# Optimization experiments

Hardware: AMD Instinct MI355X
Metric: run time of the kernel (lower is better)

The kernel has to match this reference:

```python
"""One inference step (two trunk layers) of an interleaved hybrid flow-matching backbone.

Layer i uses token mixer (i mod 2): layer 0 is 2-D neighbourhood attention over the latent grid
(learned per-head 2-D relative-position bias, latent queries also read ALL context keys in the same
softmax); layer 1 is a bidirectional real-gated linear recurrent unit (Griffin recurrent block:
GeLU gate branch, centred width-4 depthwise conv, one RG-LRU scan per direction, latent scans start
from the cached final context states). Every layer is followed by a SwiGLU FFN. Each sub-layer:
pre-RMSNorm, adaLN shift/scale from SiLU(cond) @ w_mod + b_mod, gated residual add
(cond = c for latent tokens, learned c_ctx for context tokens). One final RMSNorm.

Inputs:
  x_prompt (BATCH, SEQ, D_MODEL)          context tokens of new requests (group i)
  x_sample (DEC_BATCH, DEC_SEQ, D_MODEL)  noisy latent tokens, grid (DEC_SEQ // GRID_W) x GRID_W (group ii)
  c        (DEC_BATCH, D_MODEL)           conditioning vectors of the denoising requests
  cache_k  (DEC_BATCH, N_ATTN, PAST_LEN, N_HEADS, HEAD_DIM)  cached context keys per attention layer
  cache_v  (DEC_BATCH, N_ATTN, PAST_LEN, N_HEADS, HEAD_DIM)  cached context values per attention layer
  state_h  (DEC_BATCH, N_LRU, 2, D_LRU)   cached final context scan states (forward, backward) per LRU layer
  c_ctx    (D_MODEL,)                     learned conditioning vector of context tokens
  followed by the weights.
Returns (y_prompt, y_sample, new_cache_k, new_cache_v, new_state_h):
  y_prompt    (BATCH, SEQ, D_MODEL)
  y_sample    (DEC_BATCH, DEC_SEQ, D_MODEL)
  new_cache_k (BATCH, N_ATTN, SEQ, N_HEADS, HEAD_DIM)
  new_cache_v (BATCH, N_ATTN, SEQ, N_HEADS, HEAD_DIM)
  new_state_h (BATCH, N_LRU, 2, D_LRU)
"""
import jax, jax.numpy as jnp
from jax import lax

D_MODEL = 1024
BATCH = 16
SEQ = 256
DEPTH = 2
DEC_BATCH = 8
DEC_SEQ = 1024
PAST_LEN = 512

GRID_W = 64
N_HEADS = 16
HEAD_DIM = D_MODEL // N_HEADS
ATTN_SCALE = HEAD_DIM ** -0.5
WIN_ROWS = 8
WIN_COLS = 16
Q_BLOCK = 128
D_LRU = D_MODEL
LRU_BLOCKS = 8
LRU_BLOCK_W = D_LRU // LRU_BLOCKS
CONV_W = 4
LRU_C = 8.0
D_FF = -(-(8 * D_MODEL) // (3 * 256)) * 256
N_MOD = 6
N_ATTN = (DEPTH + 1) // 2
N_LRU = DEPTH // 2
RMS_EPS = 1e-6
NEG_INF = -1e30


def _rms_norm(x, g):
    xf = x.astype(jnp.float32)
    y = xf * lax.rsqrt(jnp.mean(xf * xf, axis=-1, keepdims=True) + RMS_EPS)
    return (y * g.astype(jnp.float32)).astype(x.dtype)


def _adaln(cond, w_mod, b_mod):
    m = jax.nn.silu(cond) @ w_mod + b_mod
    return jnp.split(m, N_MOD, axis=-1)


def _modulate(x, g, shift, scale):
    return _rms_norm(x, g) * (1 + scale[:, None, :]) + shift[:, None, :]


def _swiglu(x, w_gu, w_down):
    gate, up = jnp.split(x @ w_gu, 2, axis=-1)
    return (jax.nn.silu(gate) * up) @ w_down


def _qkv(xm, w_qkv):
    B, T, _ = xm.shape
    q, k, v = jnp.split(xm @ w_qkv, 3, axis=-1)
    shp = (B, T, N_HEADS, HEAD_DIM)
    return q.reshape(shp), k.reshape(shp), v.reshape(shp)


def _context_self_attention(q, k, v):
    B, L, H, hd = q.shape
    nb = L // Q_BLOCK
    qb = jnp.moveaxis(q.reshape(B, nb, Q_BLOCK, H, hd), 1, 0)

    def block(qblk):
        s = jnp.einsum('bqhd,bkhd->bhqk', qblk * ATTN_SCALE, k).astype(jnp.float32)
        p = jax.nn.softmax(s, axis=-1).astype(v.dtype)
        return jnp.einsum('bhqk,bkhd->bqhd', p, v)

    o = lax.map(block, qb)
    return jnp.moveaxis(o, 0, 1).reshape(B, L, H * hd)


def _neighbourhood_attention(q, k, v, ck, cv, rpb):
    B, T, H, hd = q.shape
    rows = T // GRID_W
    kh = min(WIN_ROWS, rows)
    r = jnp.arange(rows)
    row_start = jnp.clip(r - kh // 2, 0, rows - kh)
    row_idx = row_start[:, None] + jnp.arange(kh)[None, :]
    col = jnp.arange(GRID_W)
    col_start = jnp.clip(col - WIN_COLS // 2, 0, GRID_W - WIN_COLS)
    in_win = (col[None, :] >= col_start[:, None]) & (col[None, :] < col_start[:, None] + WIN_COLS)
    dr = row_idx - r[:, None] + (WIN_ROWS - 1)
    dc = jnp.clip(col[None, :] - col[:, None], -(WIN_COLS - 1), WIN_COLS - 1) + (WIN_COLS - 1)
    bias = rpb.astype(jnp.float32)[:, dr[:, None, :, None], dc[None, :, None, :]]
    bias = jnp.where(in_win[None, None, :, None, :], bias, NEG_INF)
    qg = q.reshape(B, rows, GRID_W, H, hd) * ATTN_SCALE
    kg = k.reshape(B, rows, GRID_W, H, hd)[:, row_idx]
    vg = v.reshape(B, rows, GRID_W, H, hd)[:, row_idx]
    s_lat = jnp.einsum('brqhd,brjkhd->bhrqjk', qg, kg).astype(jnp.float32) + bias[None]
    s_ctx = jnp.einsum('brqhd,bchd->bhrqc', qg, ck).astype(jnp.float32)
    n_lat = kh * GRID_W
    s = jnp.concatenate([s_lat.reshape(B, H, rows, GRID_W, n_lat), s_ctx], axis=-1)
    p = jax.nn.softmax(s, axis=-1).astype(v.dtype)
    p_lat = p[..., :n_lat].reshape(B, H, rows, GRID_W, kh, GRID_W)
    p_ctx = p[..., n_lat:]
    o = (jnp.einsum('bhrqjk,brjkhd->brqhd', p_lat, vg)
         + jnp.einsum('bhrqc,bchd->brqhd', p_ctx, cv))
    return o.reshape(B, T, H * hd)


def _centred_depthwise_conv(x, w, b):
    T = x.shape[1]
    left = CONV_W // 2
    xp = jnp.pad(x, ((0, 0), (left, CONV_W - 1 - left), (0, 0)))
    y = b
    for j in range(CONV_W):
        y = y + xp[:, j:j + T] * w[j]
    return y


def _rglru_coeffs(xc, w_a, b_a, w_i, b_i, lam):
    B, T, D = xc.shape
    xb = xc.reshape(B, T, LRU_BLOCKS, LRU_BLOCK_W)
    r = jax.nn.sigmoid(jnp.einsum('btnk,nkj->btnj', xb, w_a).reshape(B, T, D) + b_a)
    i = jax.nn.sigmoid(jnp.einsum('btnk,nkj->btnj', xb, w_i).reshape(B, T, D) + b_i)
    log_a = -LRU_C * r * jax.nn.softplus(-lam.astype(jnp.float32))
    a = jnp.exp(log_a)
    b = jnp.sqrt(-jnp.expm1(2.0 * log_a)) * (i * xc)
    return a.astype(jnp.float32), b.astype(jnp.float32)


def _linear_scan(a, b, h0, reverse):
    def step(h, ab):
        a_t, b_t = ab
        h = a_t * h + b_t
        return h, h

    h_last, hs = lax.scan(step, h0, (jnp.swapaxes(a, 0, 1), jnp.swapaxes(b, 0, 1)), reverse=reverse)
    return jnp.swapaxes(hs, 0, 1), h_last


def _lru_mixer(xm, h0, w_in, conv_w, conv_b, w_a, b_a, w_i, b_i, lam, w_out):
    gate, xr = jnp.split(xm @ w_in, 2, axis=-1)
    xc = _centred_depthwise_conv(xr, conv_w, conv_b).astype(jnp.float32)
    h0 = h0.astype(jnp.float32)
    a_f, b_f = _rglru_coeffs(xc, w_a[0], b_a[0], w_i[0], b_i[0], lam[0])
    a_b, b_b = _rglru_coeffs(xc, w_a[1], b_a[1], w_i[1], b_i[1], lam[1])
    hs_f, hT_f = _linear_scan(a_f, b_f, h0[:, 0], reverse=False)
    hs_b, hT_b = _linear_scan(a_b, b_b, h0[:, 1], reverse=True)
    y = (hs_f + hs_b).astype(xm.dtype) * jax.nn.gelu(gate)
    return y @ w_out, jnp.stack([hT_f, hT_b], axis=1)


def setup_inputs(seed: int = 0) -> dict:
    key = jax.random.key(seed)
    ks = jax.random.split(key, 32)
    f32 = jnp.float32

    def nrm(k, shape, scale):
        return jax.random.normal(k, shape, f32) * scale

    D = D_MODEL
    u = jax.random.uniform(ks[20], (N_LRU, 2, D_LRU), f32, 0.9, 0.999)
    a0 = u ** (1.0 / LRU_C)
    return {
        'x_prompt': nrm(ks[0], (BATCH, SEQ, D), 1.0),
        'x_sample': nrm(ks[1], (DEC_BATCH, DEC_SEQ, D), 1.0),
        'c': nrm(ks[2], (DEC_BATCH, D), 1.0),
        'cache_k': nrm(ks[3], (DEC_BATCH, N_ATTN, PAST_LEN, N_HEADS, HEAD_DIM), 1.0),
        'cache_v': nrm(ks[4], (DEC_BATCH, N_ATTN, PAST_LEN, N_HEADS, HEAD_DIM), 1.0),
        'state_h': nrm(ks[5], (DEC_BATCH, N_LRU, 2, D_LRU), 0.5),
        'c_ctx': nrm(ks[6], (D,), 1.0),
        'norm_g': 1.0 + nrm(ks[7], (DEPTH, 2, D), 0.02),
        'w_mod': nrm(ks[8], (DEPTH, D, N_MOD * D), 0.5 * D ** -0.5),
        'b_mod': nrm(ks[9], (DEPTH, N_MOD * D), 0.02),
        'attn_w_qkv': nrm(ks[10], (N_ATTN, D, 3 * D), D ** -0.5),
        'attn_w_o': nrm(ks[11], (N_ATTN, D, D), D ** -0.5),
        'attn_rpb': nrm(ks[12], (N_ATTN, N_HEADS, 2 * WIN_ROWS - 1, 2 * WIN_COLS - 1), 0.1),
        'lru_w_in': nrm(ks[13], (N_LRU, D, 2 * D_LRU), D ** -0.5),
        'lru_conv_w': nrm(ks[14], (N_LRU, CONV_W, D_LRU), CONV_W ** -0.5),
        'lru_conv_b': nrm(ks[15], (N_LRU, D_LRU), 0.02),
        'lru_w_a': nrm(ks[16], (N_LRU, 2, LRU_BLOCKS, LRU_BLOCK_W, LRU_BLOCK_W), LRU_BLOCK_W ** -0.5),
        'lru_b_a': nrm(ks[17], (N_LRU, 2, D_LRU), 0.02),
        'lru_w_i': nrm(ks[18], (N_LRU, 2, LRU_BLOCKS, LRU_BLOCK_W, LRU_BLOCK_W), LRU_BLOCK_W ** -0.5),
        'lru_b_i': nrm(ks[19], (N_LRU, 2, D_LRU), 0.02),
        'lru_lam': jnp.log(a0) - jnp.log1p(-a0),
        'lru_w_out': nrm(ks[21], (N_LRU, D_LRU, D), D_LRU ** -0.5),
        'ffn_w_gu': nrm(ks[22], (DEPTH, D, 2 * D_FF), D ** -0.5),
        'ffn_w_down': nrm(ks[23], (DEPTH, D_FF, D), D_FF ** -0.5),
        'final_g': 1.0 + nrm(ks[24], (D,), 0.02),
    }


def reference(x_prompt, x_sample, c, cache_k, cache_v, state_h, c_ctx, norm_g, w_mod, b_mod,
              attn_w_qkv, attn_w_o, attn_rpb, lru_w_in, lru_conv_w, lru_conv_b, lru_w_a, lru_b_a,
              lru_w_i, lru_b_i, lru_lam, lru_w_out, ffn_w_gu, ffn_w_down, final_g):
    ctx = x_prompt
    lat = x_sample
    new_k, new_v, new_h = [], [], []
    for i in range(DEPTH):
        j = i // 2
        sh1_c, sc1_c, g1_c, sh2_c, sc2_c, g2_c = _adaln(c_ctx[None, :], w_mod[i], b_mod[i])
        sh1_l, sc1_l, g1_l, sh2_l, sc2_l, g2_l = _adaln(c, w_mod[i], b_mod[i])
        xm_c = _modulate(ctx, norm_g[i, 0], sh1_c, sc1_c)
        xm_l = _modulate(lat, norm_g[i, 0], sh1_l, sc1_l)
        if i % 2 == 0:
            q_c, k_c, v_c = _qkv(xm_c, attn_w_qkv[j])
            o_c = _context_self_attention(q_c, k_c, v_c) @ attn_w_o[j]
            q_l, k_l, v_l = _qkv(xm_l, attn_w_qkv[j])
            o_l = _neighbourhood_attention(q_l, k_l, v_l, cache_k[:, j], cache_v[:, j], attn_rpb[j]) @ attn_w_o[j]
            new_k.append(k_c)
            new_v.append(v_c)
        else:
            lru_p = (lru_w_in[j], lru_conv_w[j], lru_conv_b[j], lru_w_a[j], lru_b_a[j],
                     lru_w_i[j], lru_b_i[j], lru_lam[j], lru_w_out[j])
            h0_c = jnp.zeros((ctx.shape[0], 2, D_LRU), jnp.float32)
            o_c, h_c = _lru_mixer(xm_c, h0_c, *lru_p)
            o_l, _ = _lru_mixer(xm_l, state_h[:, j], *lru_p)
            new_h.append(h_c)
        ctx = ctx + g1_c[:, None, :] * o_c
        lat = lat + g1_l[:, None, :] * o_l
        f_c = _swiglu(_modulate(ctx, norm_g[i, 1], sh2_c, sc2_c), ffn_w_gu[i], ffn_w_down[i])
        f_l = _swiglu(_modulate(lat, norm_g[i, 1], sh2_l, sc2_l), ffn_w_gu[i], ffn_w_down[i])
        ctx = ctx + g2_c[:, None, :] * f_c
        lat = lat + g2_l[:, None, :] * f_l
    y_prompt = _rms_norm(ctx, final_g)
    y_sample = _rms_norm(lat, final_g)
    return (y_prompt, y_sample, jnp.stack(new_k, axis=1), jnp.stack(new_v, axis=1), jnp.stack(new_h, axis=1))
```

## Files before the change

### kernel.hip

```cpp
#include <hip/hip_runtime.h>
#include <hip/hip_cooperative_groups.h>
#include <cstdio>
#include <cstdint>
namespace cg = cooperative_groups;

#define LAS __attribute__((address_space(3)))
typedef unsigned short bf16_t;
typedef short bf16x8 __attribute__((ext_vector_type(8)));
typedef short s16x4 __attribute__((ext_vector_type(4)));
typedef float f32x4 __attribute__((ext_vector_type(4)));
typedef float f32x2 __attribute__((ext_vector_type(2)));
typedef float f32x16 __attribute__((ext_vector_type(16)));
typedef unsigned u32x4 __attribute__((ext_vector_type(4)));
typedef unsigned u32x2 __attribute__((ext_vector_type(2)));
typedef __bf16 bf16x2_t __attribute__((ext_vector_type(2)));

constexpr int D = 1024, MC = 4096, ML = 8192, MT = MC + ML, FF = 2816, NQKV = 3072, NMOD = 6144;
constexpr float LOG2E = 1.4426950408889634f;
constexpr float RMS_EPS = 1e-6f;

constexpr size_t MiB = 1u << 20;
constexpr size_t WS_MOD = 0;
constexpr size_t WS_FCNT = 768 * 1024;
constexpr size_t WS_SSQ = 512 * 1024;
constexpr size_t WS_WQKV = 1 * MiB, WS_WO = 7 * MiB, WS_WGU = 9 * MiB, WS_WDN = 31 * MiB, WS_WIN = 42 * MiB, WS_WOUT = 46 * MiB, WS_WG = 48 * MiB;
constexpr size_t WS_CK = 49 * MiB, WS_CV = 57 * MiB;
constexpr size_t WS_PF = 49 * MiB;
constexpr size_t WS_XN = 65 * MiB;
constexpr size_t WS_Q = 89 * MiB, WS_K = 113 * MiB, WS_V = 137 * MiB;
constexpr size_t WS_H = 89 * MiB;
constexpr size_t WS_GATE = 89 * MiB, WS_XR = 113 * MiB, WS_Y = 113 * MiB;
constexpr size_t WS_XN2 = 161 * MiB;
constexpr size_t WS_PB = 137 * MiB;
constexpr size_t WS_XB = 185 * MiB;
constexpr size_t WS_HLF = 209 * MiB, WS_HLB = 161 * MiB;
constexpr size_t WS_SUMP = 250 * MiB;
constexpr size_t WS_SUME = 250 * MiB + 512 * 1024;
constexpr size_t WS_SHW = 252 * MiB;
constexpr int SHW_OFF0 = 0, SHW_OFF1 = 9 * 5632, SHW_OFF2 = 9 * 5632 + 9 * 2048;
constexpr size_t WS_END = 256 * MiB;

constexpr int LDS_BYTES = 143360;
constexpr int AB_PITCH = 1056;
constexpr int HST_OFF = 128 * AB_PITCH;

enum { I_x_prompt = 0, I_x_sample = 1, I_c = 2, I_cache_k = 3, I_cache_v = 4, I_state_h = 5, I_c_ctx = 6, I_norm_g = 7, I_w_mod = 8, I_b_mod = 9, I_w_qkv = 10, I_w_o = 11, I_rpb = 12, I_w_in = 13, I_conv_w = 14, I_conv_b = 15, I_w_a = 16, I_b_a = 17, I_w_i = 18, I_b_i = 19, I_lam = 20, I_w_out = 21, I_w_gu = 22, I_w_down = 23, I_final_g = 24, I_out = 25, I_ws = 26 };
constexpr int PTAB_OFF = LDS_BYTES - 256;
struct PT {
    LAS const unsigned long long* t;
    __device__ __forceinline__ unsigned long long raw(int i) const { const unsigned long long v = t[i]; const unsigned lo = __builtin_amdgcn_readfirstlane((unsigned)v), hi = __builtin_amdgcn_readfirstlane((unsigned)(v >> 32)); return ((unsigned long long)hi << 32) | lo; }
    __device__ __forceinline__ const float* f(int i) const { return (const float*)(const __attribute__((address_space(1))) float*)raw(i); }
    __device__ __forceinline__ float* out() const { return (float*)(__attribute__((address_space(1))) float*)raw(I_out); }
    __device__ __forceinline__ unsigned char* ws() const { return (unsigned char*)(__attribute__((address_space(1))) unsigned char*)raw(I_ws); }
};
constexpr size_t OUT_Y = 0, OUT_NK = (size_t)MT * D, OUT_NV = OUT_NK + (size_t)MC * D, OUT_NH = OUT_NV + (size_t)MC * D;
constexpr int CST_OFF = HST_OFF + 1024;
__device__ __forceinline__ int tid_l(int wv) { int l; asm volatile("v_mbcnt_lo_u32_b32 %0, -1, 0\n\tv_mbcnt_hi_u32_b32 %0, -1, %0" : "=v"(l)); return wv * 64 + l; }
__device__ __forceinline__ int bx_l() { int b = blockIdx.x; asm volatile("" : "+s"(b)); return b; }
__device__ __forceinline__ int gd_l() { int g = gridDim.x; asm volatile("" : "+s"(g)); return g; }

constexpr size_t WS_BAR = 448 * 1024;
constexpr int BARST_OFF = PTAB_OFF + 224;
#define XB_TMO      128
#define XB_XCNT(j)  (256  + 64 * (j))
#define XB_XSUB(j)  (1280 + 64 * (j))
#define XB_XGEN(j)  (2304 + 64 * (j))
#define XB_TOP      3328
#define XB_TOPGEN   3392
#define XCD_BAR_WORDS 3456
#define XB_SPIN_CAP (1u << 18)
__device__ __forceinline__ unsigned xb_ld(unsigned* p)              { return __hip_atomic_load(p, __ATOMIC_RELAXED, __HIP_MEMORY_SCOPE_AGENT); }
__device__ __forceinline__ unsigned xb_add(unsigned* p, unsigned v) { return __hip_atomic_fetch_add(p, v, __ATOMIC_RELAXED, __HIP_MEMORY_SCOPE_AGENT); }
__device__ __forceinline__ unsigned xb_xcc_id() { return (unsigned)__builtin_amdgcn_s_getreg((3 << 11) | 20) & 0xFu; }
#define XB_SPIN(cond, bar) do { unsigned _sp = 0; while (cond) { __builtin_amdgcn_s_sleep(1); \
    if ((++_sp & 255u) == 0u) { if (xb_ld(&(bar)[XB_TMO])) break; if (_sp > XB_SPIN_CAP) { atomicAdd(&(bar)[XB_TMO], 1u); break; } } } } while (0)
// ... 18 lines not shown
        volatile LAS unsigned* st = (volatile LAS unsigned*)(lds + BARST_OFF);
        const unsigned x = xb_xcc_id();
        __builtin_amdgcn_s_waitcnt(0);
        unsigned nloc = st[0], nx = st[1];
        if (nloc == 0u) { xcd_barrier_complete(bar, x, nloc, nx); st[0] = nloc; st[1] = nx; }
        const unsigned old = xb_add(&bar[XB_XSUB(x)], 1u);
        const unsigned gen = old / nloc;
        if (old + 1u == (gen + 1u) * nloc) {
            __builtin_amdgcn_fence(__ATOMIC_RELEASE, "agent");
            asm volatile("s_waitcnt vmcnt(0)" ::: "memory");
            const unsigned og = xb_add(&bar[XB_TOP], 1u);
            const unsigned tg = og / nx;
            if (og + 1u == (tg + 1u) * nx) xb_add(&bar[XB_TOPGEN], 1u);
            else XB_SPIN(xb_ld(&bar[XB_TOPGEN]) == tg, bar);
            __builtin_amdgcn_fence(__ATOMIC_ACQUIRE, "agent");
            xb_add(&bar[XB_XGEN(x)], 1u);
            asm volatile("s_waitcnt vmcnt(0)" ::: "memory");
        } else {
            XB_SPIN(xb_ld(&bar[XB_XGEN(x)]) == gen, bar);
            __builtin_amdgcn_fence(__ATOMIC_ACQUIRE, "agent");
            asm volatile("s_waitcnt vmcnt(0)" ::: "memory");
        }
    }
    __syncthreads();
}
__device__ __forceinline__ unsigned pk_bf16(float lo, float hi) { f32x2 v = {lo, hi}; bf16x2_t b = __builtin_convertvector(v, bf16x2_t); return __builtin_bit_cast(unsigned, b); }
__device__ __forceinline__ float bf_lo(unsigned u) { return __uint_as_float(u << 16); }
__device__ __forceinline__ float bf_hi(unsigned u) { return __uint_as_float(u & 0xffff0000u); }
__device__ __forceinline__ float fast_rcp(float x) { return __builtin_amdgcn_rcpf(x); }
__device__ __forceinline__ float fast_exp2(float x) { return __builtin_amdgcn_exp2f(x); }
__device__ __forceinline__ float sigmoid_f(float x) { return fast_rcp(1.f + fast_exp2(-x * LOG2E)); }
__device__ __forceinline__ float silu_f(float x) { return x * sigmoid_f(x); }
__device__ __forceinline__ float gelu_tanh_f(float x) { const float u = 0.7978845608028654f * (x + 0.044715f * x * x * x); return x * sigmoid_f(2.f * u); }
__device__ __forceinline__ float shfl_xor_l(float v, int mask, int lane) { return __int_as_float(__builtin_amdgcn_ds_bpermute((lane ^ mask) << 2, __float_as_int(v))); }
__device__ __forceinline__ float wave_sum(float v, int lane) {
#pragma unroll
    for (int o = 1; o < 64; o <<= 1) v += shfl_xor_l(v, o, lane);
    return v;
}
namespace pg8 {
#define PG8_LAS __attribute__((address_space(3)))
constexpr int BM = 256, BK = 64, HALF = 128, HTB = HALF * BK * 2  , STAGE_BYTES = 8 * HTB, NXCD = 8, WGM = 4;

__host__ __device__ __forceinline__ int lds_byte(int r, int c) { const int st = (r >> 4) * 2 + (c >> 5), rr = r & 15, cc = c & 31, ob = rr * 64 + cc * 2; return st * 1024 + (ob ^ (((ob >> 9) & 1) << 5)); }
__host__ __device__ __forceinline__ void stage_rc(int b, int& R, int& C) { const int st = b / 1024, sb = b % 1024, swz = sb ^ (((sb >> 9) & 1) << 5); R = (st >> 1) * 16 + swz / 64; C = (st & 1) * 32 + (swz % 64) / 2; }
__host__ __device__ __forceinline__ int perm32(int rho) { const int n = rho >> 4, i = rho & 15; return 8 * (i >> 2) + 4 * n + (i & 3); }

struct Unit { int pm, pn; };
struct Gemm { const bf16_t* A; const bf16_t* Bt; int M, N, K, lda, ldb, wv; };

struct StaticOrder {
    int nM, nN, nwg, G, c;
    int reps = 1;
    __host__ __device__ void init(int M, int N, int G_, int c_) { nM = M / BM; nN = N / BM; nwg = nM * nN; G = G_; c = c_; }
    __host__ __device__ bool next(int i, Unit& u) const {
        const long L = (long)(i / reps) * G + c; if (L >= nwg) return false;
        int wgid = (int)L; { const int q = nwg / NXCD, r = nwg % NXCD, xcd = wgid % NXCD, off = wgid / NXCD; wgid = (xcd < r ? xcd * (q + 1) : r * (q + 1) + (xcd - r) * q) + off; }
        const int nig = WGM * nN, gid = wgid / nig, fm = gid * WGM, gsz = (nM - fm) < WGM ? (nM - fm) : WGM;
        u.pm = fm + ((wgid % nig) % gsz); u.pn = (wgid % nig) / gsz; return true;
    }
    __device__ __forceinline__ void a_ready(const Unit&) const {}
    __device__ __forceinline__ void done(const Unit&) const {}
};


template <class Epi, class Sched, bool ALIGN_EPI = false, bool SP2 = false>
__device__ __forceinline__ void gemm_phase(PG8_LAS unsigned char* lds, const Gemm g, const Sched& S, const Epi& E) {
    int wid_ = g.wv; asm volatile("" : "+s"(wid_));
    const int tid = tid_l(wid_), wid = wid_, lane = tid & 63, wr = wid >> 2, wc = wid & 3, fr = lane & 15, fq = lane >> 4;
    const int K = g.K, nt = K / BK;
    unsigned voffA[2], voffB[2];
#pragma unroll
    for (int i = 0; i < 2; ++i) { int R, C; stage_rc(tid * 16 + i * 8192, R, C); const int Rb = Epi::PERM ? ((R & ~31) + perm32(R & 31)) : R;
        voffA[i] = (unsigned)(R * g.lda + C) * 2u; voffB[i] = (unsigned)(Rb * g.ldb + C) * 2u; }
    const size_t kstep = (size_t)(BK * 2);
    const size_t hstepA = (size_t)HALF * g.lda * 2, hstepB = (size_t)HALF * g.ldb * 2;
    const size_t tstepA = 2 * hstepA, tstepB = 2 * hstepB;
    const unsigned ldsw = (unsigned)wid * 1024u;
    const int aoff = lds_byte(wr * 64 + fr, fq * 8), boff = lds_byte(wc * 32 + fr, fq * 8);
#define PG8_SA(b, h) (((b) * 2 + (h)) * HTB)
#define PG8_SB(b, h) ((4 + (b) * 2 + (h)) * HTB)
#define PG8_STAGE(bufoff, gbase, voff) do { _Pragma("unroll") for (int _i = 0; _i < 2; ++_i) \
        __builtin_amdgcn_global_load_lds((const unsigned*)((const char*)(gbase) + (voff)[_i]), (PG8_LAS unsigned*)(lds + (bufoff) + ldsw + _i * 8192), 16, 0, 0); } while (0)
#define PG8_LDA(dst, b, h) do { _Pragma("unroll") for (int m = 0; m < 4; ++m) _Pragma("unroll") for (int k = 0; k < 2; ++k) dst[m][k] = *(const PG8_LAS bf16x8*)(lds + PG8_SA(b, h) + aoff + m * 2048 + k * 1024); } while (0)
#define PG8_LDB(dst, b, h) do { _Pragma("unroll") for (int n = 0; n < 2; ++n) _Pragma("unroll") for (int k = 0; k < 2; ++k) dst[n][k] = *(const PG8_LAS bf16x8*)(lds + PG8_SB(b, h) + boff + n * 2048 + k * 1024); } while (0)
#define PG8_MMA(ai, bj, At, Bt) do { __builtin_amdgcn_s_setprio(1); _Pragma("unroll") for (int m = 0; m < 4; ++m) _Pragma("unroll") for (int n = 0; n < 2; ++n) _Pragma("unroll") for (int k = 0; k < 2; ++k) \
        acc[ai][bj][m][n] = __builtin_amdgcn_mfma_f32_16x16x32_bf16(Bt[n][k], At[m][k], acc[ai][bj][m][n], 0, 0, 0); __builtin_amdgcn_s_setprio(0); } while (0)
#define PG8_WAIT_V(n) asm volatile("s_waitcnt vmcnt(" #n ")" ::: "memory")
#define PG8_WAIT_L(n) asm volatile("s_waitcnt lgkmcnt(" #n ")" ::: "memory")
#define PG8_BAR __builtin_amdgcn_s_barrier()
#define PG8_SCHED __builtin_amdgcn_sched_barrier(0)
    Unit cur, nxt; int ui = 0;
    if (!S.next(0, cur)) return;
    f32x4 acc[2][2][4][2];
#pragma unroll
    for (int a = 0; a < 2; ++a)
#pragma unroll
        for (int b = 0; b < 2; ++b)
#pragma unroll
            for (int m = 0; m < 4; ++m)
#pragma unroll
                for (int n = 0; n < 2; ++n) acc[a][b][m][n] = (f32x4){0.f, 0.f, 0.f, 0.f};
    bf16x8 At[4][2], B0[2][2], B1[2][2];
    const char* cA = (const char*)g.A + (size_t)cur.pm * tstepA; const char* cB = (const char*)g.Bt + (size_t)cur.pn * tstepB;
    S.a_ready(cur);
    if constexpr (SP2) {
        PG8_STAGE(PG8_SB(0, 0), cB, voffB); PG8_STAGE(PG8_SB(0, 1), cB + hstepB, voffB); PG8_STAGE(PG8_SA(0, 0), cA, voffA); PG8_STAGE(PG8_SA(0, 1), cA + hstepA, voffA);
        if (wr == 1) PG8_BAR;
// ... 27 lines not shown
            PG8_WAIT_V(8); PG8_WAIT_L(0); PG8_BAR; PG8_MMA(1, 0, At, B0); PG8_MMA(1, 1, At, B1); PG8_BAR; PG8_SCHED;
            } else {
            PG8_LDB(B0, 0, 0); PG8_SCHED; PG8_LDA(At, 0, 0); PG8_STAGE(PG8_SA(1, 1), a1 + hstepA, voffA);
            PG8_WAIT_L(8); PG8_BAR; PG8_WAIT_L(0); PG8_MMA(0, 0, At, B0); PG8_BAR; PG8_SCHED;
            PG8_LDB(B1, 0, 1); PG8_STAGE(PG8_SB(0, 0), b2, voffB);
            PG8_BAR; PG8_WAIT_L(0); PG8_MMA(0, 1, At, B1); PG8_BAR;
            PG8_LDA(At, 0, 1); PG8_STAGE(PG8_SA(0, 0), a2, voffA);
            PG8_BAR; PG8_WAIT_L(0); PG8_MMA(1, 0, At, B0); PG8_BAR; PG8_SCHED;
            PG8_STAGE(PG8_SB(0, 1), b2 + hstepB, voffB);
            PG8_WAIT_V(6); PG8_BAR; PG8_MMA(1, 1, At, B1); PG8_BAR;
            PG8_LDB(B0, 1, 0); PG8_SCHED; PG8_LDA(At, 1, 0); PG8_STAGE(PG8_SA(0, 1), a2 + hstepA, voffA);
            PG8_WAIT_L(8); PG8_BAR; PG8_WAIT_L(0); PG8_MMA(0, 0, At, B0); PG8_BAR; PG8_SCHED;
            PG8_LDB(B1, 1, 1); PG8_STAGE(PG8_SB(1, 0), b3, voffB);
            PG8_BAR; PG8_WAIT_L(0); PG8_MMA(0, 1, At, B1); PG8_BAR;
            PG8_LDA(At, 1, 1); PG8_STAGE(PG8_SA(1, 0), a3, voffA);
            PG8_BAR; PG8_WAIT_L(0); PG8_MMA(1, 0, At, B0); PG8_BAR; PG8_SCHED;
            PG8_STAGE(PG8_SB(1, 1), b3 + hstepB, voffB);
            PG8_WAIT_V(6); PG8_BAR; PG8_MMA(1, 1, At, B1); PG8_BAR;
            }
        }
        if constexpr (ALIGN_EPI) { if (wr == 0) PG8_BAR; }
        if constexpr (!Epi::AFTER_DRAIN) { E(acc, cur, wr, wc, fr, fq); S.done(cur); }
        if (!has_next) break;
#pragma unroll
        for (int a = 0; a < 2; ++a)
#pragma unroll
            for (int b = 0; b < 2; ++b)
#pragma unroll
                for (int m = 0; m < 4; ++m)
#pragma unroll
                    for (int n = 0; n < 2; ++n) acc[a][b][m][n] = (f32x4){0.f, 0.f, 0.f, 0.f};
        cur = nxt; cA = nA; cB = nB; ++ui;
        if constexpr (ALIGN_EPI) { if (wr == 1) PG8_BAR; }
    }
    PG8_WAIT_V(0);
    if constexpr (!ALIGN_EPI) { if (wr == 0) PG8_BAR; }
    PG8_BAR;
    if constexpr (Epi::AFTER_DRAIN) { E.fused(acc, cur, wr, wc, fr, fq, lds, wid, lane); S.done(cur); }
#undef PG8_SA
#undef PG8_SB
#undef PG8_STAGE
#undef PG8_LDA
#undef PG8_LDB
#undef PG8_MMA
#undef PG8_WAIT_V
#undef PG8_WAIT_L
#undef PG8_BAR
#undef PG8_SCHED
}
}

namespace pg8 {
struct OneUnit {
    __device__ bool next(int i, Unit& u) const { if (i) return false; u.pm = 0; u.pn = 0; return true; }
    __device__ __forceinline__ void a_ready(const Unit&) const {}
    __device__ __forceinline__ void done(const Unit&) const {}
};
typedef f32x4 AccT[2][2][4][2];

struct EpiQKV {
    static constexpr bool PERM = true, AFTER_DRAIN = false;
    bf16_t* Q; float* newk; float qscale;
    __device__ __forceinline__ void operator()(const AccT& acc, const Unit& u, int wr, int wc, int fr, int fq) const {
        const int t = u.pn >> 2;
        bf16_t* base = Q + (size_t)t * MT * D;
        const float sc = t == 0 ? qscale : 1.f;
        float* fo = newk + (size_t)(t - 1) * MC * D;
        const bool wf = (t != 0) && (u.pm < MC / 256);
        const int colt = (u.pn & 3) * 256 + wc * 32 + 8 * fq, row0 = u.pm * 256 + wr * 64 + fr;
#pragma unroll
        for (int ai = 0; ai < 2; ++ai)
#pragma unroll
            for (int m = 0; m < 4; ++m) {
                const size_t ro = (size_t)(row0 + ai * 128 + m * 16) * D;
#pragma unroll
                for (int bj = 0; bj < 2; ++bj) {
                    const f32x4 v0 = acc[ai][bj][m][0] * sc, v1 = acc[ai][bj][m][1] * sc;
                    u32x4 w; w.x = pk_bf16(v0[0], v0[1]); w.y = pk_bf16(v0[2], v0[3]); w.z = pk_bf16(v1[0], v1[1]); w.w = pk_bf16(v1[2], v1[3]);
                    *(u32x4*)(base + ro + colt + bj * 128) = w;
                    if (wf) { *(f32x4*)(fo + ro + colt + bj * 128) = v0; *(f32x4*)(fo + ro + colt + bj * 128 + 4) = v1; }
                }
            }
    }
};
template <bool FUSE, bool SRCF32> struct EpiResT {
    static constexpr bool PERM = true, AFTER_DRAIN = false;
    const float *xa, *xb;
    bf16_t* xres;
    const float* gate;
    bf16_t* XNo; const float* gn; const float* scv; float* ssq;
    __device__ __forceinline__ void operator()(const AccT& acc, const Unit& u, int wr, int wc, int fr, int fq) const {
        const bool isc = u.pm < MC / 256;
        const int cv = isc ? 8 : ((u.pm - MC / 256) >> 2);
        const float* src = isc ? xa : xb - (size_t)MC * D;
        const int col0 = u.pn * 256 + wc * 32 + 8 * fq, row0 = u.pm * 256 + wr * 64 + fr;
        f32x4 gv[2][2], gm[2][2];
#pragma unroll
        for (int bj = 0; bj < 2; ++bj)
#pragma unroll
            for (int n = 0; n < 2; ++n) {
                const int c = col0 + bj * 128 + n * 4;
                gv[bj][n] = *(const f32x4*)(gate + (size_t)cv * NMOD + c);
                if (FUSE) gm[bj][n] = *(const f32x4*)(gn + c) * (*(const f32x4*)(scv + (size_t)cv * NMOD + c) + 1.f);
            }
#pragma unroll
        for (int ai = 0; ai < 2; ++ai)
#pragma unroll
// ... 631 lines not shown
    const f32x4 b0 = *(const f32x4*)(cb + ch), b1 = *(const f32x4*)(cb + ch + 4);
#pragma unroll
    for (int r = 0; r < 8; ++r) {
        f32x4 y0 = b0, y1 = b1;
#pragma unroll
        for (int j = 0; j < 4; ++j) { const u32x4 xw = x[r + j];
            y0 += w0[j] * (f32x4){bf_lo(xw.x), bf_hi(xw.x), bf_lo(xw.y), bf_hi(xw.y)}; y1 += w1[j] * (f32x4){bf_lo(xw.z), bf_hi(xw.z), bf_lo(xw.w), bf_hi(xw.w)}; }
        u32x4 o; o.x = pk_bf16(y0[0], y0[1]); o.y = pk_bf16(y0[2], y0[3]); o.z = pk_bf16(y1[0], y1[1]); o.w = pk_bf16(y1[2], y1[3]);
        *(u32x4*)(XC + (size_t)(r0 + r) * D + ch) = o;
    }
    asm volatile("s_waitcnt vmcnt(0)" ::: "memory");
    __syncthreads();
}

__device__ __forceinline__ void lru_combine_phase(int wv, const unsigned char* ws, bf16_t* Y) {
    const bf16_t* HLF = (const bf16_t*)(ws + WS_HLF); const bf16_t* HLB = (const bf16_t*)(ws + WS_HLB);
    const bf16_t* PF = (const bf16_t*)(ws + WS_PF); const bf16_t* PB = (const bf16_t*)(ws + WS_PB); const bf16_t* GT = (const bf16_t*)(ws + WS_GATE);
    const float* sE = (const float*)(ws + WS_SUME); const float* sP = (const float*)(ws + WS_SUMP);
    const size_t n8 = (size_t)MT * D / 8;
#pragma unroll 2
    for (size_t i = (size_t)bx_l() * 512 + tid_l(wv), st_ = (size_t)gd_l() * 512; i < n8; i += st_) {
        const int row = (int)(i >> 7), c = (int)(i & 127) * 8;
        const size_t off = (size_t)row * D + c;
        const u32x4 hf = *(const u32x4*)(HLF + off), hb = *(const u32x4*)(HLB + off), gt = *(const u32x4*)(GT + off);
        float h[8] = {bf_lo(hf.x) + bf_lo(hb.x), bf_hi(hf.x) + bf_hi(hb.x), bf_lo(hf.y) + bf_lo(hb.y), bf_hi(hf.y) + bf_hi(hb.y),
                      bf_lo(hf.z) + bf_lo(hb.z), bf_hi(hf.z) + bf_hi(hb.z), bf_lo(hf.w) + bf_lo(hb.w), bf_hi(hf.w) + bf_hi(hb.w)};
        if (row >= MC) {
            const int q = row >> 8, ci = (q - 16) & 3, q0 = q - ci;
            const u32x4 pf = *(const u32x4*)(PF + off - (size_t)MC * D), pb = *(const u32x4*)(PB + off - (size_t)MC * D);
            f32x4 tf0 = {0.f, 0.f, 0.f, 0.f}, tf1 = tf0, tb0 = tf0, tb1 = tf0;
            for (int cc = 0; cc < ci; ++cc) { const float* e = sE + (size_t)(q0 + cc) * D + c; const float* p = sP + (size_t)(q0 + cc) * D + c;
                tf0 = *(const f32x4*)e + *(const f32x4*)p * tf0; tf1 = *(const f32x4*)(e + 4) + *(const f32x4*)(p + 4) * tf1; }
            for (int cc = 3; cc > ci; --cc) { const float* e = sE + (size_t)(48 + q0 + cc) * D + c; const float* p = sP + (size_t)(48 + q0 + cc) * D + c;
                tb0 = *(const f32x4*)e + *(const f32x4*)p * tb0; tb1 = *(const f32x4*)(e + 4) + *(const f32x4*)(p + 4) * tb1; }
            h[0] += bf_lo(pf.x) * tf0[0] + bf_lo(pb.x) * tb0[0]; h[1] += bf_hi(pf.x) * tf0[1] + bf_hi(pb.x) * tb0[1];
            h[2] += bf_lo(pf.y) * tf0[2] + bf_lo(pb.y) * tb0[2]; h[3] += bf_hi(pf.y) * tf0[3] + bf_hi(pb.y) * tb0[3];
            h[4] += bf_lo(pf.z) * tf1[0] + bf_lo(pb.z) * tb1[0]; h[5] += bf_hi(pf.z) * tf1[1] + bf_hi(pb.z) * tb1[1];
            h[6] += bf_lo(pf.w) * tf1[2] + bf_lo(pb.w) * tb1[2]; h[7] += bf_hi(pf.w) * tf1[3] + bf_hi(pb.w) * tb1[3];
        }
        u32x4 o;
        o.x = pk_bf16(h[0] * bf_lo(gt.x), h[1] * bf_hi(gt.x)); o.y = pk_bf16(h[2] * bf_lo(gt.y), h[3] * bf_hi(gt.y));
        o.z = pk_bf16(h[4] * bf_lo(gt.z), h[5] * bf_hi(gt.z)); o.w = pk_bf16(h[6] * bf_lo(gt.w), h[7] * bf_hi(gt.w));
        *(u32x4*)(Y + off) = o;
    }
}

#ifndef PG8_SP2
#define PG8_SP2 true
#endif
#ifndef PG8_ALIGN
#define PG8_ALIGN true
#endif

__device__ __forceinline__ void shw_phase(int wv, const PT pt, LAS unsigned char* lds, const bool layer1, int bx, int G) {
    const int tid = tid_l(wv), lane = tid & 63;
    unsigned char* ws = pt.ws();
    const int b1 = (G * 68) >> 8;
    const int site = !layer1 ? 0 : (bx < b1 ? 1 : 2);
    const int lb = site == 2 ? bx - b1 : bx, nb = site == 0 ? G : (site == 1 ? b1 : G - b1);
    LAS float* sl = (LAS float*)lds;
    const float* mod = (const float*)(ws + WS_MOD);
    const int l = site ? 1 : 0, chunk = (site == 1) ? 0 : 3, N = (site == 1) ? 2 * D : 2 * FF;
    const bf16_t* Wt = site == 0 ? (const bf16_t*)(ws + WS_WGU) : (site == 1 ? (const bf16_t*)(ws + WS_WIN) : (const bf16_t*)(ws + WS_WGU) + (size_t)2 * FF * D);
    float* out = (float*)(ws + WS_SHW) + (site == 0 ? SHW_OFF0 : (site == 1 ? SHW_OFF1 : SHW_OFF2));
    __syncthreads();
#pragma unroll
    for (int r = 0; r < 3; ++r) {
        float v[6];
#pragma unroll
        for (int j = 0; j < 6; ++j) { const int i = tid + 512 * (6 * r + j); v[j] = mod[((size_t)l * 9 + (i >> 10)) * NMOD + chunk * D + (i & 1023)]; }
#pragma unroll
        for (int j = 0; j < 6; ++j) sl[tid + 512 * (6 * r + j)] = v[j];
    }
    __syncthreads();
    const int step = nb * 8;
    int n = lb * 8 + wv;
    u32x2 wa[4];
    if (n < N) {
#pragma unroll
        for (int j = 0; j < 4; ++j) wa[j] = *(const u32x2*)(Wt + (size_t)n * D + 4 * lane + 256 * j);
    }
    for (; n < N; n += step) {
        u32x2 wb[4];
        const int n2 = n + step;
        if (n2 < N) {
#pragma unroll
            for (int j = 0; j < 4; ++j) wb[j] = *(const u32x2*)(Wt + (size_t)n2 * D + 4 * lane + 256 * j);
        }
        float res = 0.f;
#pragma unroll
        for (int cv = 0; cv < 9; ++cv) {
            float s = 0.f;
#pragma unroll
            for (int j = 0; j < 4; ++j) { const f32x4 v = *(const LAS f32x4*)(sl + cv * D + 4 * lane + 256 * j); s += (v[0] * bf_lo(wa[j].x) + v[1] * bf_hi(wa[j].x)) + (v[2] * bf_lo(wa[j].y) + v[3] * bf_hi(wa[j].y)); }
            s = wave_sum(s, lane);
            if (lane == cv) res = s;
        }
        if (lane < 9) out[(size_t)lane * N + n] = res;
#pragma unroll
        for (int j = 0; j < 4; ++j) wa[j] = wb[j];
    }
    __syncthreads();
}

#ifndef PHMASK
#define PHMASK 0xffff
#endif
constexpr int PHM = PHMASK;
__global__ void __launch_bounds__(512, 2) fwd_megakernel(Args a) {
    extern __shared__ __attribute__((aligned(16))) unsigned char lds_raw[];
    LAS unsigned char* lds = (LAS unsigned char*)lds_raw;
    cg::grid_group grid = cg::this_grid();
// ... 1 lines not shown
    {
        LAS unsigned long long* tw = (LAS unsigned long long*)(lds + PTAB_OFF);
        if (threadIdx.x == 0) {
            tw[0] = (unsigned long long)a.x_prompt; tw[1] = (unsigned long long)a.x_sample; tw[2] = (unsigned long long)a.c; tw[3] = (unsigned long long)a.cache_k; tw[4] = (unsigned long long)a.cache_v;
            tw[5] = (unsigned long long)a.state_h; tw[6] = (unsigned long long)a.c_ctx; tw[7] = (unsigned long long)a.norm_g; tw[8] = (unsigned long long)a.w_mod; tw[9] = (unsigned long long)a.b_mod;
            tw[10] = (unsigned long long)a.w_qkv; tw[11] = (unsigned long long)a.w_o; tw[12] = (unsigned long long)a.rpb; tw[13] = (unsigned long long)a.w_in; tw[14] = (unsigned long long)a.conv_w;
            tw[15] = (unsigned long long)a.conv_b; tw[16] = (unsigned long long)a.w_a; tw[17] = (unsigned long long)a.b_a; tw[18] = (unsigned long long)a.w_i; tw[19] = (unsigned long long)a.b_i;
            tw[20] = (unsigned long long)a.lam; tw[21] = (unsigned long long)a.w_out; tw[22] = (unsigned long long)a.w_gu; tw[23] = (unsigned long long)a.w_down; tw[24] = (unsigned long long)a.final_g;
            tw[25] = (unsigned long long)a.out; tw[26] = (unsigned long long)a.ws;
            LAS unsigned* st = (LAS unsigned*)(lds + BARST_OFF); st[0] = 0u; st[1] = 0u;
            (void)xb_add((unsigned*)(a.ws + WS_BAR) + XB_XCNT(xb_xcc_id()), 1u);
        }
        __syncthreads();
        if (a.out == nullptr) grid.sync();
    }
#define GSYNC() do { for (int rs_ = 0; rs_ < REP_SYNC; ++rs_) xcd_barrier(pt, lds, wv); } while (0)
    const PT pt{(LAS const unsigned long long*)(lds + PTAB_OFF)};
#define WSP(off) (pt.ws() + (off))
#define MODP ((float*)WSP(WS_MOD))
#define XNP ((bf16_t*)WSP(WS_XN))
#define XRES (pt.out() + OUT_Y)
#define XBP ((bf16_t*)WSP(WS_XB))
#define SSQP(i) ((float*)WSP(WS_SSQ) + (size_t)(i) * MT)

    if (PHM & 1) p0_prologue(wv, pt, lds);
    GSYNC();
    if (PHM & 2) for (int rep_ = 0; rep_ < REP_THIN; ++rep_) norm_phase(wv, pt.f(I_x_prompt), pt.f(I_x_sample), pt.f(I_norm_g), MODP, 0, XNP);
    GSYNC();
    if (PHM & 4) { pg8::Gemm g{XNP, (const bf16_t*)WSP(WS_WQKV), MT, NQKV, D, D, D, wv}; pg8::StaticOrder S; S.init(MT, NQKV, gd_l(), bx_l()); S.reps = REP_GEMM;
      pg8::EpiQKV E{(bf16_t*)WSP(WS_Q), pt.out() + OUT_NK, 0.125f * LOG2E};
      pg8::gemm_phase<pg8::EpiQKV, pg8::StaticOrder, PG8_ALIGN, PG8_SP2>(lds, g, S, E); }
    {
        const int G_ = gd_l(), c_ = bx_l(), nwg_ = (MT / 256) * (NQKV / 256), maxu_ = (nwg_ + G_ - 1) / G_, full_ = nwg_ - (maxu_ - 1) * G_;
        int rank_ = c_, n_ = G_;
        if (full_ < G_) { rank_ = c_ - full_; n_ = c_ >= full_ ? G_ - full_ : 0; }
        if (n_ > 0) { tr_items(wv, pt, lds, 16 * 96, 16 * 96 + 16 * 32 + 16 * 176 + 44 * 32, rank_ * 8 + wv, n_ * 8); cache_conv(wv, pt, rank_, n_); }
    }
    GSYNC();
    if (PHM & 8) for (int rep_ = 0; rep_ < REP_ATT; ++rep_) for (int vc = bx_l(), G_ = gd_l(); vc < 256; vc += G_) {
        const int bh = vc >> 1;
#pragma unroll 1
        for (int gi = 0; gi < 2; ++gi)
            att::unit<true>(wv, lds, bh >> 4, bh & 15, 2 * (vc & 1) + gi, (const bf16_t*)WSP(WS_Q), (const bf16_t*)WSP(WS_K), (const bf16_t*)WSP(WS_V), (const bf16_t*)WSP(WS_CK), (const bf16_t*)WSP(WS_CV), XNP, pt.f(I_rpb));
        att::unit<false>(wv, lds, vc >> 4, vc & 15, 0, (const bf16_t*)WSP(WS_Q), (const bf16_t*)WSP(WS_K), (const bf16_t*)WSP(WS_V), nullptr, nullptr, XNP, nullptr);
    }
    GSYNC();
    if (PHM & 16)
#pragma unroll 1
    for (int rp_ = REP_P4 - 1; rp_ >= 0; --rp_) { pg8::Gemm g{XNP, (const bf16_t*)WSP(WS_WO), MT, D, D, D, D, wv}; pg8::StaticOrder S; S.init(MT, D, gd_l(), bx_l());
      pg8::EpiResT<true, true> E{pt.f(I_x_prompt), pt.f(I_x_sample), XBP, MODP + 2 * D, (bf16_t*)WSP(WS_XN2), pt.f(I_norm_g) + D, MODP + 4 * D, rp_ ? (float*)WSP(WS_HLF) : SSQP(0)};
      pg8::gemm_phase<pg8::EpiResT<true, true>, pg8::StaticOrder, PG8_ALIGN, PG8_SP2>(lds, g, S, E); }
    {
        const int G_ = gd_l(), c_ = bx_l(), nwg_ = (MT / 256) * (D / 256);
        if (nwg_ < G_) { if (c_ >= nwg_) { adaln_tasks(wv, pt, lds, 1, c_ - nwg_, G_ - nwg_); shw_phase(wv, pt, lds, false, c_ - nwg_, G_ - nwg_); } }
        else { adaln_tasks(wv, pt, lds, 1, c_, G_); shw_phase(wv, pt, lds, false, c_, G_); }
    }
    GSYNC();
    if (PHM & 512) { pg8::Gemm g{(const bf16_t*)WSP(WS_XN2), (const bf16_t*)WSP(WS_WGU), MT, 2 * FF, D, D, D, wv}; pg8::StaticOrder S; S.init(MT, 2 * FF, gd_l(), bx_l()); S.reps = REP_GEMM;
      pg8::EpiSwiglu E{(bf16_t*)WSP(WS_H), SSQP(0), (const float*)WSP(WS_SHW) + SHW_OFF0};
      pg8::gemm_phase<pg8::EpiSwiglu, pg8::StaticOrder, PG8_ALIGN, PG8_SP2>(lds, g, S, E); }
    {
        const int G_ = gd_l(), c_ = bx_l(), nwg_ = (MT / 256) * (2 * FF / 256), maxu_ = (nwg_ + G_ - 1) / G_, full_ = nwg_ - (maxu_ - 1) * G_;
        int rank_ = c_, n_ = G_;
        if (full_ < G_) { rank_ = c_ - full_; n_ = c_ >= full_ ? G_ - full_ : 0; }
        if (n_ > 0) tr_items(wv, pt, lds, 16 * 96 + 16 * 32 + 16 * 176 + 44 * 32, 12288, rank_ * 8 + wv, n_ * 8);
    }
    GSYNC();
    if (PHM & 16) { pg8::Gemm g{(const bf16_t*)WSP(WS_H), (const bf16_t*)WSP(WS_WDN), MT, D, FF, FF, FF, wv}; pg8::StaticOrder S; S.init(MT, D, gd_l(), bx_l());
      pg8::EpiResT<true, false> E{nullptr, nullptr, XBP, MODP + 5 * D, XNP, pt.f(I_norm_g) + 2 * D, MODP + (size_t)9 * NMOD + 1 * D, SSQP(1)};
      pg8::gemm_phase<pg8::EpiResT<true, false>, pg8::StaticOrder, PG8_ALIGN, PG8_SP2>(lds, g, S, E); }
    {
        const int G_ = gd_l(), c_ = bx_l(), nwg_ = (MT / 256) * (D / 256);
        if (nwg_ < G_) { if (c_ >= nwg_) shw_phase(wv, pt, lds, true, c_ - nwg_, G_ - nwg_); }
        else shw_phase(wv, pt, lds, true, c_, G_);
    }
    GSYNC();
    if (PHM & 32) { pg8::Gemm g{XNP, (const bf16_t*)WSP(WS_WIN), MT, 2 * D, D, D, D, wv}; pg8::StaticOrder S; S.init(MT, 2 * D, gd_l(), bx_l()); S.reps = REP_GEMM;
      pg8::EpiWin E{(bf16_t*)WSP(WS_GATE), (bf16_t*)WSP(WS_XR), SSQP(1), (const float*)WSP(WS_SHW) + SHW_OFF1};
      pg8::gemm_phase<pg8::EpiWin, pg8::StaticOrder, PG8_ALIGN, PG8_SP2>(lds, g, S, E); }
    GSYNC();
    if (PHM & 128)
#pragma unroll 1
    for (int uu = bx_l(), G_ = gd_l(); uu < 768 * REP_LRU; uu += G_) {
        const int u = uu % 768;
        const int dir = u & 1, n = (u >> 1) & 7, q = u >> 4;
        const float* h0 = nullptr;
        if (q >= 16) { const int b = (q - 16) >> 2, ci = (q - 16) & 3; if ((dir == 0 && ci == 0) || (dir == 1 && ci == 3)) h0 = pt.f(I_state_h) + ((size_t)b * 2 + dir) * D; }
        conv_slab(wv, (const bf16_t*)WSP(WS_XR), pt.f(I_conv_w), pt.f(I_conv_b), XNP, q, n);
        pg8::Gemm g{XNP + (size_t)q * 256 * D + n * 128, (const bf16_t*)WSP(WS_WG) + (size_t)(n * 2 + dir) * 256 * 128, 256, 256, 128, D, 128, wv};
        pg8::OneUnit S;
        pg8::EpiLru E{pt.t, h0, q * 256, n * 128, dir, q};
        pg8::gemm_phase<pg8::EpiLru, pg8::OneUnit, false, false>(lds, g, S, E);
    }
    GSYNC();
    if (PHM & 256) for (int rep_ = 0; rep_ < REP_THIN; ++rep_) lru_combine_phase(wv, pt.ws(), (bf16_t*)WSP(WS_Y));
    GSYNC();
    if (PHM & 16) { pg8::Gemm g{(const bf16_t*)WSP(WS_Y), (const bf16_t*)WSP(WS_WOUT), MT, D, D, D, D, wv}; pg8::StaticOrder S; S.init(MT, D, gd_l(), bx_l());
      pg8::EpiResT<true, false> E{nullptr, nullptr, XBP, MODP + (size_t)9 * NMOD + 2 * D, XNP, pt.f(I_norm_g) + 3 * D, MODP + (size_t)9 * NMOD + 4 * D, SSQP(2)};
      pg8::gemm_phase<pg8::EpiResT<true, false>, pg8::StaticOrder, PG8_ALIGN, PG8_SP2>(lds, g, S, E); }
    GSYNC();
    if (PHM & 512) { pg8::Gemm g{XNP, (const bf16_t*)WSP(WS_WGU) + (size_t)2 * FF * D, MT, 2 * FF, D, D, D, wv}; pg8::StaticOrder S; S.init(MT, 2 * FF, gd_l(), bx_l()); S.reps = REP_GEMM;
      pg8::EpiSwiglu E{(bf16_t*)WSP(WS_H), SSQP(2), (const float*)WSP(WS_SHW) + SHW_OFF2};
      pg8::gemm_phase<pg8::EpiSwiglu, pg8::StaticOrder, PG8_ALIGN, PG8_SP2>(lds, g, S, E); }
    GSYNC();
    if (gd_l() >= (MT / 256) * (D / 256)) {
        pg8::Gemm g{(const bf16_t*)WSP(WS_H), (const bf16_t*)WSP(WS_WDN) + (size_t)D * FF, MT, D, FF, FF, FF, wv}; pg8::StaticOrder S; S.init(MT, D, gd_l(), bx_l());
        pg8::EpiResFinal E{XBP, MODP + (size_t)9 * NMOD + 5 * D, SSQP(3), (unsigned*)WSP(WS_FCNT), pt.f(I_final_g), XRES};
        pg8::gemm_phase<pg8::EpiResFinal, pg8::StaticOrder, PG8_ALIGN, PG8_SP2>(lds, g, S, E);
    } else {
        { pg8::Gemm g{(const bf16_t*)WSP(WS_H), (const bf16_t*)WSP(WS_WDN) + (size_t)D * FF, MT, D, FF, FF, FF, wv}; pg8::StaticOrder S; S.init(MT, D, gd_l(), bx_l());
          pg8::EpiResT<false, false> E{nullptr, nullptr, XBP, MODP + (size_t)9 * NMOD + 5 * D, nullptr, nullptr, nullptr, nullptr};
          pg8::gemm_phase<pg8::EpiResT<false, false>, pg8::StaticOrder, PG8_ALIGN, PG8_SP2>(lds, g, S, E); }
        GSYNC();
        final_norm_phase(wv, XBP, XRES, pt.f(I_final_g));
    }
}

extern "C" void kernel_launch(void* const* d_in, const int* in_sizes, int n_in, void* d_out, int out_size, void* d_ws, size_t ws_size, hipStream_t stream) {
    static int grid = 0;
    if (grid == 0) {
        int dev = 0, cus = 0, per_cu = 0;
        (void)hipGetDevice(&dev);
        (void)hipDeviceGetAttribute(&cus, hipDeviceAttributeMultiprocessorCount, dev);
        (void)hipFuncSetAttribute((const void*)fwd_megakernel, hipFuncAttributeMaxDynamicSharedMemorySize, LDS_BYTES);
        (void)hipOccupancyMaxActiveBlocksPerMultiprocessor(&per_cu, (const void*)fwd_megakernel, 512, LDS_BYTES);
        if (per_cu < 1) { fprintf(stderr, "kernel_launch: occupancy query says %d blocks per CU\n", per_cu); per_cu = 1; }
        grid = cus * per_cu;
        if (ws_size < WS_END) { fprintf(stderr, "kernel_launch: workspace too small (%zu < %zu)\n", ws_size, (size_t)WS_END); grid = -1; }
    }
    if (grid < 0) return;
    (void)hipMemsetAsync((char*)d_ws + WS_MOD, 0, 1024 * 1024, stream);
    Args a{};
// ... 8 lines not shown
```

Before: 948.0 us.

## Rebalance side tasks across idle workgroups in persistent-kernel phases

The shw_phase work that was split between two sites after the down-projection GEMM is now separated. Site 2 (the layer-1 FFN shift/scale weights) moves into the tail of the LRU input GEMM phase, where workgroups that receive fewer units are otherwise idle. Part of the tr_items work is moved out of the post-gate/up GEMM tail into the post-down-GEMM tail. A few scheduling helpers are also force-inlined. The aim is to fill idle workgroup slots before grid syncs, at the cost of more complex phase dependencies.

```diff
diff --git a/kernel.hip b/kernel.hip
--- a/kernel.hip
+++ b/kernel.hip
@@ -21,6 +21,7 @@
 
 constexpr size_t MiB = 1u << 20;
 constexpr size_t WS_MOD = 0;
+constexpr size_t WS_YCNT = 832 * 1024;
 constexpr size_t WS_FCNT = 768 * 1024;
 constexpr size_t WS_SSQ = 512 * 1024;
 constexpr size_t WS_WQKV = 1 * MiB, WS_WO = 7 * MiB, WS_WGU = 9 * MiB, WS_WDN = 31 * MiB, WS_WIN = 42 * MiB, WS_WOUT = 46 * MiB, WS_WG = 48 * MiB;
@@ -145,8 +146,8 @@
 struct StaticOrder {
     int nM, nN, nwg, G, c;
     int reps = 1;
-    __host__ __device__ void init(int M, int N, int G_, int c_) { nM = M / BM; nN = N / BM; nwg = nM * nN; G = G_; c = c_; }
-    __host__ __device__ bool next(int i, Unit& u) const {
+    __host__ __device__ __forceinline__ void init(int M, int N, int G_, int c_) { nM = M / BM; nN = N / BM; nwg = nM * nN; G = G_; c = c_; }
+    __host__ __device__ __forceinline__ bool next(int i, Unit& u) const {
         const long L = (long)(i / reps) * G + c; if (L >= nwg) return false;
         int wgid = (int)L; { const int q = nwg / NXCD, r = nwg % NXCD, xcd = wgid % NXCD, off = wgid / NXCD; wgid = (xcd < r ? xcd * (q + 1) : r * (q + 1) + (xcd - r) * q) + off; }
         const int nig = WGM * nN, gid = wgid / nig, fm = gid * WGM, gsz = (nM - fm) < WGM ? (nM - fm) : WGM;
@@ -280,7 +281,7 @@
 
 namespace pg8 {
 struct OneUnit {
-    __device__ bool next(int i, Unit& u) const { if (i) return false; u.pm = 0; u.pn = 0; return true; }
+    __device__ __forceinline__ bool next(int i, Unit& u) const { if (i) return false; u.pm = 0; u.pn = 0; return true; }
     __device__ __forceinline__ void a_ready(const Unit&) const {}
     __device__ __forceinline__ void done(const Unit&) const {}
 };
@@ -1018,12 +1019,10 @@
 #define PG8_ALIGN true
 #endif
 
-__device__ __forceinline__ void shw_phase(int wv, const PT pt, LAS unsigned char* lds, const bool layer1, int bx, int G) {
+__device__ __forceinline__ void shw_phase(int wv, const PT pt, LAS unsigned char* lds, const int site, int bx, int G) {
     const int tid = tid_l(wv), lane = tid & 63;
     unsigned char* ws = pt.ws();
-    const int b1 = (G * 68) >> 8;
-    const int site = !layer1 ? 0 : (bx < b1 ? 1 : 2);
-    const int lb = site == 2 ? bx - b1 : bx, nb = site == 0 ? G : (site == 1 ? b1 : G - b1);
+    const int lb = bx, nb = G;
     LAS float* sl = (LAS float*)lds;
     const float* mod = (const float*)(ws + WS_MOD);
     const int l = site ? 1 : 0, chunk = (site == 1) ? 0 : 3, N = (site == 1) ? 2 * D : 2 * FF;
@@ -1131,8 +1130,8 @@
       pg8::gemm_phase<pg8::EpiResT<true, true>, pg8::StaticOrder, PG8_ALIGN, PG8_SP2>(lds, g, S, E); }
     {
         const int G_ = gd_l(), c_ = bx_l(), nwg_ = (MT / 256) * (D / 256);
-        if (nwg_ < G_) { if (c_ >= nwg_) { adaln_tasks(wv, pt, lds, 1, c_ - nwg_, G_ - nwg_); shw_phase(wv, pt, lds, false, c_ - nwg_, G_ - nwg_); } }
-        else { adaln_tasks(wv, pt, lds, 1, c_, G_); shw_phase(wv, pt, lds, false, c_, G_); }
+        if (nwg_ < G_) { if (c_ >= nwg_) { adaln_tasks(wv, pt, lds, 1, c_ - nwg_, G_ - nwg_); shw_phase(wv, pt, lds, 0, c_ - nwg_, G_ - nwg_); } }
+        else { adaln_tasks(wv, pt, lds, 1, c_, G_); shw_phase(wv, pt, lds, 0, c_, G_); }
     }
     GSYNC();
     if (PHM & 512) { pg8::Gemm g{(const bf16_t*)WSP(WS_XN2), (const bf16_t*)WSP(WS_WGU), MT, 2 * FF, D, D, D, wv}; pg8::StaticOrder S; S.init(MT, 2 * FF, gd_l(), bx_l()); S.reps = REP_GEMM;
@@ -1142,7 +1141,7 @@
         const int G_ = gd_l(), c_ = bx_l(), nwg_ = (MT / 256) * (2 * FF / 256), maxu_ = (nwg_ + G_ - 1) / G_, full_ = nwg_ - (maxu_ - 1) * G_;
         int rank_ = c_, n_ = G_;
         if (full_ < G_) { rank_ = c_ - full_; n_ = c_ >= full_ ? G_ - full_ : 0; }
-        if (n_ > 0) tr_items(wv, pt, lds, 16 * 96 + 16 * 32 + 16 * 176 + 44 * 32, 12288, rank_ * 8 + wv, n_ * 8);
+        if (n_ > 0) tr_items(wv, pt, lds, 16 * 96 + 16 * 32 + 2 * 16 * 176 + 44 * 32, 12288, rank_ * 8 + wv, n_ * 8);
     }
     GSYNC();
     if (PHM & 16) { pg8::Gemm g{(const bf16_t*)WSP(WS_H), (const bf16_t*)WSP(WS_WDN), MT, D, FF, FF, FF, wv}; pg8::StaticOrder S; S.init(MT, D, gd_l(), bx_l());
@@ -1150,13 +1149,20 @@
       pg8::gemm_phase<pg8::EpiResT<true, false>, pg8::StaticOrder, PG8_ALIGN, PG8_SP2>(lds, g, S, E); }
     {
         const int G_ = gd_l(), c_ = bx_l(), nwg_ = (MT / 256) * (D / 256);
-        if (nwg_ < G_) { if (c_ >= nwg_) shw_phase(wv, pt, lds, true, c_ - nwg_, G_ - nwg_); }
-        else shw_phase(wv, pt, lds, true, c_, G_);
+        int rank_ = c_, n_ = G_;
+        if (nwg_ < G_) { rank_ = c_ - nwg_; n_ = c_ >= nwg_ ? G_ - nwg_ : 0; }
+        if (n_ > 0) { shw_phase(wv, pt, lds, 1, rank_, n_); tr_items(wv, pt, lds, 16 * 96 + 16 * 32 + 16 * 176 + 44 * 32, 16 * 96 + 16 * 32 + 2 * 16 * 176 + 44 * 32, rank_ * 8 + wv, n_ * 8); }
     }
     GSYNC();
     if (PHM & 32) { pg8::Gemm g{XNP, (const bf16_t*)WSP(WS_WIN), MT, 2 * D, D, D, D, wv}; pg8::StaticOrder S; S.init(MT, 2 * D, gd_l(), bx_l()); S.reps = REP_GEMM;
       pg8::EpiWin E{(bf16_t*)WSP(WS_GATE), (bf16_t*)WSP(WS_XR), SSQP(1), (const float*)WSP(WS_SHW) + SHW_OFF1};
       pg8::gemm_phase<pg8::EpiWin, pg8::StaticOrder, PG8_ALIGN, PG8_SP2>(lds, g, S, E); }
+    {
+        const int G_ = gd_l(), c_ = bx_l(), nwg_ = (MT / 256) * (2 * D / 256), maxu_ = (nwg_ + G_ - 1) / G_, full_ = nwg_ - (maxu_ - 1) * G_;
+        int rank_ = c_, n_ = G_;
+        if (full_ < G_) { rank_ = c_ - full_; n_ = c_ >= full_ ? G_ - full_ : 0; }
+        if (n_ > 0) shw_phase(wv, pt, lds, 2, rank_, n_);
+    }
     GSYNC();
     if (PHM & 128)
 #pragma unroll 1
```

Measured after the change: 943.8 us. No clear change (-0.4%).
